# Optimization experiments

Measured on AMD Instinct MI355X. Metric: run time of the kernel, lower is better.

## Reference

```python
import math
import jax, jax.numpy as jnp
from jax import lax
import numpy as np


D_MODEL = 1024
BATCH = 2
SEQ = 8192
DEPTH = 4

D_MIX = D_MODEL
SSD_WIDTH = D_MIX // 2
SSD_HEADDIM = 64
SSD_HEADS = SSD_WIDTH // SSD_HEADDIM
SSD_GROUPS = 2
SSD_HEADS_PER_GROUP = SSD_HEADS // SSD_GROUPS
SSD_STATE = 128
SSD_XBC = SSD_WIDTH + 2 * SSD_GROUPS * SSD_STATE
CONV_WIDTH = 4
CHUNK = 128
ATTN_WIDTH = D_MIX - SSD_WIDTH
DIFF_HEAD_DIM = 64
DIFF_HEADS = ATTN_WIDTH // (2 * DIFF_HEAD_DIM)
DIFF_V_DIM = 2 * DIFF_HEAD_DIM
ATTN_QK = DIFF_HEADS * 2 * DIFF_HEAD_DIM
ATTN_V = DIFF_HEADS * DIFF_V_DIM
Q_BLOCK = 128
ROPE_THETA = 10000.0
D_FF = -(-(8 * D_MODEL) // (3 * 256)) * 256
IN_SPLITS = (SSD_WIDTH, SSD_XBC, SSD_HEADS, ATTN_QK, ATTN_QK, ATTN_V)
D_IN_PROJ = SSD_WIDTH + SSD_XBC + SSD_HEADS + 2 * ATTN_QK + ATTN_V
ALPHA = (2 * DEPTH) ** 0.25
BETA = (8 * DEPTH) ** -0.25
N_MOD = 6
EPS = 1e-5


def layer_norm(x, g, b):
    xf = x.astype(jnp.float32)
    mu = jnp.mean(xf, -1, keepdims=True)
    var = jnp.mean(jnp.square(xf - mu), -1, keepdims=True)
    return ((xf - mu) * lax.rsqrt(var + EPS) * g + b).astype(x.dtype)


def rms_norm(x, g):
    xf = x.astype(jnp.float32)
    return (xf * lax.rsqrt(jnp.mean(xf * xf, -1, keepdims=True) + EPS) * g).astype(x.dtype)


def rope_tables(seq, dim):
    inv = 1.0 / (ROPE_THETA ** (jnp.arange(0, dim, 2, dtype=jnp.float32) / dim))
    ang = jnp.arange(seq, dtype=jnp.float32)[:, None] * inv[None, :]
    ang = jnp.concatenate([ang, ang], -1)
    return jnp.cos(ang), jnp.sin(ang)


def apply_rope(x, cos, sin):
    half = x.shape[-1] // 2
    rot = jnp.concatenate([-x[..., half:], x[..., :half]], -1)
    shape = (1, cos.shape[0]) + (1,) * (x.ndim - 3) + (cos.shape[1],)
    return x * cos.reshape(shape) + rot * sin.reshape(shape)


def causal_depthwise_conv(u, w, b):
    k = w.shape[0]
    out = lax.conv_general_dilated(
        u, w[:, None, :].astype(u.dtype), window_strides=(1,), padding=((k - 1, 0),),
        dimension_numbers=('NWC', 'WIO', 'NWC'), feature_group_count=u.shape[-1])
    return out + b


def segsum_exp(a):
    cs = jnp.cumsum(a, -1)
    n = a.shape[-1]
    diff = cs[..., :, None] - cs[..., None, :]
    mask = jnp.tril(jnp.ones((n, n), dtype=bool))
    return jnp.exp(jnp.where(mask, diff, -jnp.inf))


def ssd_chunked(xs, a, bm, cm):
    f32 = jnp.float32
    xs, a, bm, cm = xs.astype(f32), a.astype(f32), bm.astype(f32), cm.astype(f32)
    b, s, g, e, p = xs.shape
    n = bm.shape[-1]
    c = s // CHUNK
    xs = xs.reshape(b, c, CHUNK, g, e, p)
    bm = bm.reshape(b, c, CHUNK, g, n)
    cm = cm.reshape(b, c, CHUNK, g, n)
    a = a.reshape(b, c, CHUNK, g, e).transpose(0, 3, 4, 1, 2)
    a_cs = jnp.cumsum(a, -1)
    lmat = segsum_exp(a)
    cb = jnp.einsum('bclgn,bcsgn->bgcls', cm, bm)
    y_diag = jnp.einsum('bgcls,bgecls,bcsgep->bclgep', cb, lmat, xs)
    decay_states = jnp.exp(a_cs[..., -1:] - a_cs)
    states = jnp.einsum('bclgn,bgecl,bclgep->bcgepn', bm, decay_states, xs)
    chunk_decay = jnp.exp(a_cs[..., -1])

    def step(h, inp):
        st, dec = inp
        return dec[..., None, None] * h + st, h

    h0 = jnp.zeros((b, g, e, p, n), f32)
    _, prev = lax.scan(step, h0, (states.transpose(1, 0, 2, 3, 4, 5),
                                  chunk_decay.transpose(3, 0, 1, 2)))
    prev = prev.transpose(1, 0, 2, 3, 4, 5)
    y_off = jnp.einsum('bclgn,bcgepn,bgecl->bclgep', cm, prev, jnp.exp(a_cs))
    return (y_diag + y_off).reshape(b, s, g, e, p)


def diff_attention(q, k, v, lam):
    b, s, nh, _, d = q.shape
    nblk = s // Q_BLOCK
    qb = q.reshape(b, nblk, Q_BLOCK, nh, 2, d).transpose(1, 0, 2, 3, 4, 5)
    key_pos = jnp.arange(s)

    def block(args):
        qi, i = args
        scores = jnp.einsum('bqhmd,bkhmd->bhmqk', qi, k, preferred_element_type=jnp.float32)
        q_pos = i * Q_BLOCK + jnp.arange(Q_BLOCK)
        mask = key_pos[None, :] <= q_pos[:, None]
        prob = jax.nn.softmax(jnp.where(mask, scores, -jnp.inf), axis=-1)
        w = prob[:, :, 0] - lam * prob[:, :, 1]
        return jnp.einsum('bhqk,bkhv->bqhv', w.astype(v.dtype), v)

    out = lax.map(block, (qb, jnp.arange(nblk)))
    return out.transpose(1, 0, 2, 3, 4).reshape(b, s, nh, v.shape[-1])


def hybrid_mixer(h, w_in, conv_w, conv_b, dt_bias, a_log, d_skip, ssd_norm_w,
                 lam_qk, attn_norm_w, w_out, lambda_init, cos, sin):
    b, s, _ = h.shape
    proj = h @ w_in
    offs = np.cumsum(IN_SPLITS)[:-1].tolist()
    z, xbc, dt, q, k, v = jnp.split(proj, offs, axis=-1)

    xbc = jax.nn.silu(causal_depthwise_conv(xbc, conv_w, conv_b))
    xs, bm, cm = jnp.split(xbc, [SSD_WIDTH, SSD_WIDTH + SSD_GROUPS * SSD_STATE], axis=-1)
    xs = xs.reshape(b, s, SSD_GROUPS, SSD_HEADS_PER_GROUP, SSD_HEADDIM)
    bm = bm.reshape(b, s, SSD_GROUPS, SSD_STATE)
    cm = cm.reshape(b, s, SSD_GROUPS, SSD_STATE)
    dt = jax.nn.softplus(dt.astype(jnp.float32) + dt_bias.astype(jnp.float32))
    dt = dt.reshape(b, s, SSD_GROUPS, SSD_HEADS_PER_GROUP)
    a_head = -jnp.exp(a_log.astype(jnp.float32)).reshape(SSD_GROUPS, SSD_HEADS_PER_GROUP)
    y = ssd_chunked(xs * dt[..., None], a_head * dt, bm, cm)
    y = y + d_skip.reshape(SSD_GROUPS, SSD_HEADS_PER_GROUP)[:, :, None] * xs
    y = y.reshape(b, s, SSD_WIDTH) * jax.nn.silu(z.astype(jnp.float32))
    y = rms_norm(y.reshape(b, s, SSD_GROUPS, SSD_WIDTH // SSD_GROUPS),
                 ssd_norm_w.reshape(SSD_GROUPS, SSD_WIDTH // SSD_GROUPS))
    y_ssd = y.reshape(b, s, SSD_WIDTH).astype(h.dtype)

    q = q.reshape(b, s, DIFF_HEADS, 2, DIFF_HEAD_DIM)
    k = k.reshape(b, s, DIFF_HEADS, 2, DIFF_HEAD_DIM)
    v = v.reshape(b, s, DIFF_HEADS, DIFF_V_DIM)
    q = (apply_rope(q, cos, sin) * (DIFF_HEAD_DIM ** -0.5)).astype(h.dtype)
    k = apply_rope(k, cos, sin).astype(h.dtype)
    lq = lam_qk.astype(jnp.float32)
    lam = jnp.exp(jnp.sum(lq[0] * lq[1])) - jnp.exp(jnp.sum(lq[2] * lq[3])) + lambda_init
    o = diff_attention(q, k, v, lam)
    o = rms_norm(o, attn_norm_w) * (1.0 - lambda_init)
    y_attn = o.reshape(b, s, ATTN_WIDTH).astype(h.dtype)

    return jnp.concatenate([y_ssd, y_attn], axis=-1) @ w_out


def swiglu(h, w_gate_up, w_down):
    g, u = jnp.split(h @ w_gate_up, 2, axis=-1)
    return (jax.nn.silu(g) * u) @ w_down


def setup_inputs(seed: int = 0) -> dict:
    key = jax.random.key(seed)
    ks = jax.random.split(key, 22)
    f32 = jnp.float32
    L = DEPTH

    def nrm(k, shape, scale):
        return jax.random.normal(k, shape, f32) * scale

    x = nrm(ks[0], (BATCH, SEQ, D_MODEL), 1.0)
    c = nrm(ks[1], (BATCH, D_MODEL), 1.0)
    w_mod = nrm(ks[2], (L, D_MODEL, N_MOD * D_MODEL), 0.01)
    b_mod = nrm(ks[3], (L, N_MOD * D_MODEL), 0.01)
    w_in = nrm(ks[4], (L, D_MODEL, D_IN_PROJ), D_MODEL ** -0.5)
    conv_w = nrm(ks[5], (L, CONV_WIDTH, SSD_XBC), CONV_WIDTH ** -0.5)
    conv_b = nrm(ks[6], (L, SSD_XBC), 0.02)
    dt0 = jnp.exp(jax.random.uniform(ks[7], (L, SSD_HEADS), f32, math.log(1e-3), math.log(1e-1)))
    dt_bias = dt0 + jnp.log(-jnp.expm1(-dt0))
    a_log = jnp.log(jax.random.uniform(ks[8], (L, SSD_HEADS), f32, 1.0, 16.0))
    d_skip = 1.0 + nrm(ks[9], (L, SSD_HEADS), 0.02)
    ssd_norm_w = 1.0 + nrm(ks[10], (L, SSD_WIDTH), 0.02)
    lam_qk = nrm(ks[11], (L, 4, DIFF_HEAD_DIM), 0.1)
    attn_norm_w = 1.0 + nrm(ks[12], (L, DIFF_V_DIM), 0.02)
    w_out = nrm(ks[13], (L, D_MIX, D_MODEL), BETA * D_MIX ** -0.5)
    ln1_g = 1.0 + nrm(ks[14], (L, D_MODEL), 0.02)
    ln1_b = nrm(ks[15], (L, D_MODEL), 0.02)
    w_gate_up = nrm(ks[16], (L, D_MODEL, 2 * D_FF), D_MODEL ** -0.5)
    w_down = nrm(ks[17], (L, D_FF, D_MODEL), BETA * D_FF ** -0.5)
    ln2_g = 1.0 + nrm(ks[18], (L, D_MODEL), 0.02)
    ln2_b = nrm(ks[19], (L, D_MODEL), 0.02)
    return {'x': x, 'c': c, 'w_mod': w_mod, 'b_mod': b_mod, 'w_in': w_in,
            'conv_w': conv_w, 'conv_b': conv_b, 'dt_bias': dt_bias, 'a_log': a_log,
            'd_skip': d_skip, 'ssd_norm_w': ssd_norm_w, 'lam_qk': lam_qk,
            'attn_norm_w': attn_norm_w, 'w_out': w_out, 'ln1_g': ln1_g, 'ln1_b': ln1_b,
            'w_gate_up': w_gate_up, 'w_down': w_down, 'ln2_g': ln2_g, 'ln2_b': ln2_b}


def reference(x, c, w_mod, b_mod, w_in, conv_w, conv_b, dt_bias, a_log, d_skip,
              ssd_norm_w, lam_qk, attn_norm_w, w_out, ln1_g, ln1_b, w_gate_up,
              w_down, ln2_g, ln2_b):
    cos, sin = rope_tables(x.shape[1], DIFF_HEAD_DIM)
    cond = jax.nn.silu(c)
    for l in range(DEPTH):
        mod = (cond @ w_mod[l] + b_mod[l])[:, None, :]
        shift1, scale1, gate1, shift2, scale2, gate2 = jnp.split(mod, N_MOD, axis=-1)
        lambda_init = 0.8 - 0.6 * math.exp(-0.3 * l)
        h = x * (1.0 + scale1) + shift1
        y = hybrid_mixer(h, w_in[l], conv_w[l], conv_b[l], dt_bias[l], a_log[l], d_skip[l],
                         ssd_norm_w[l], lam_qk[l], attn_norm_w[l], w_out[l],
                         lambda_init, cos, sin)
        x = layer_norm(ALPHA * x + (1.0 + gate1) * y, ln1_g[l], ln1_b[l])
        h = x * (1.0 + scale2) + shift2
        y = swiglu(h, w_gate_up[l], w_down[l])
        x = layer_norm(ALPHA * x + (1.0 + gate2) * y, ln2_g[l], ln2_b[l])
    return x
```

## Files before the change

kernel.hip:

```cpp
#include <hip/hip_runtime.h>
#include <hip/hip_cooperative_groups.h>
#include <cstdio>
#include <cstdint>
namespace cg = cooperative_groups;
__device__ __forceinline__ int opaque_tid() { int t = threadIdx.x; asm volatile("" : "+v"(t)); return t; }
namespace pg8 {
#define PG8_LAS __attribute__((address_space(3)))
typedef unsigned short bf16_t;
typedef short bf16x8 __attribute__((ext_vector_type(8)));
typedef float f32x4 __attribute__((ext_vector_type(4)));
typedef unsigned u32x4 __attribute__((ext_vector_type(4)));
constexpr int BM = 256, BK = 64, HALF = 128, HTB = HALF * BK * 2  , STAGE_BYTES = 8 * HTB, NXCD = 8, WGM = 8;

__host__ __device__ __forceinline__ int lds_byte(int r, int c) { const int st = (r >> 4) * 2 + (c >> 5), rr = r & 15, cc = c & 31, ob = rr * 64 + cc * 2; return st * 1024 + (ob ^ (((ob >> 9) & 1) << 5)); }
__host__ __device__ __forceinline__ void stage_rc(int b, int& R, int& C) { const int st = b / 1024, sb = b % 1024, swz = sb ^ (((sb >> 9) & 1) << 5); R = (st >> 1) * 16 + swz / 64; C = (st & 1) * 32 + (swz % 64) / 2; }
__host__ __device__ __forceinline__ int perm32(int rho) { const int n = rho >> 4, i = rho & 15; return 8 * (i >> 2) + 4 * n + (i & 3); }

struct Unit { int pm, pn; };
struct Gemm { const bf16_t* A; const bf16_t* Bt; int M, N, K; };

struct StaticOrder {
    int nM, nN, nwg, G, c;
    __host__ __device__ void init(int M, int N, int G_, int c_) { nM = M / BM; nN = N / BM; nwg = nM * nN; G = G_; c = c_; }
    __host__ __device__ bool next(int i, Unit& u) const {
// ... 390 lines not shown
    KRD(GL,3); GAPB(o[1]=__builtin_amdgcn_mfma_f32_32x32x16_bf16(PAF(2),VFR(6),o[1],0,0,0), C1,4); \
    GAPB(o[0]=__builtin_amdgcn_mfma_f32_32x32x16_bf16(PAF(3),VFR(3),o[0],0,0,0), C1,8); \
    GAPB(o[1]=__builtin_amdgcn_mfma_f32_32x32x16_bf16(PAF(3),VFR(7),o[1],0,0,0), C1,12); \
    }while(0)
  int t=1;
  #undef CMASK
  #define CMASK(P0,P1,t) do{}while(0)
  for(;t+5<NT;t+=2){
    STEP(pB0,pB1,pA0,pA1,t,true,true,true);     WAIT_BAR(2); RESC(); ROT();
    STEP(pA0,pA1,pB0,pB1,t+1,true,true,true);   WAIT_BAR(2); RESC(); ROT();
  }
  #undef CMASK
  #define CMASK(P0,P1,t) do{int jb_=(t)-(NT-4); if(jb_>=0)cmask(P0,P1,jb_,qrel,hi);}while(0)
  #define ENDW(tt) do{ if((tt)+3<NT){WAIT_BAR(2);} else if((tt)+2<NT){WAIT_BAR(1);} else {WAIT_BAR(0);} }while(0)
  for(;t+1<NT;t+=2){
    STEP(pB0,pB1,pA0,pA1,t,(t+3<NT),(t+1<NT),(t+1<NT));       ENDW(t);   RESC(); ROT();
    STEP(pA0,pA1,pB0,pB1,t+1,(t+4<NT),(t+2<NT),(t+2<NT));     ENDW(t+1); RESC(); ROT();
  }
  STEP(pB0,pB1,pA0,pA1,NT-1,false,false,false); RESC();
  { float sacc=pB0[0]+pB0[1]; _Pragma("unroll") for(int r=2;r<16;++r)sacc+=pB0[r]; _Pragma("unroll") for(int r=0;r<16;++r)sacc+=pB1[r]; l_reg+=sacc;
    pw0=(u32x4){PKW(pB0,0),PKW(pB0,2),PKW(pB0,4),PKW(pB0,6)};pw1=(u32x4){PKW(pB0,8),PKW(pB0,10),PKW(pB0,12),PKW(pB0,14)};pw2=(u32x4){PKW(pB1,0),PKW(pB1,2),PKW(pB1,4),PKW(pB1,6)};pw3=(u32x4){PKW(pB1,8),PKW(pB1,10),PKW(pB1,12),PKW(pB1,14)};
    SBAR(); pv(o,vb0+sl_cur,PAF(0),PAF(1),PAF(2),PAF(3)); }
  #undef PKW
  #undef PAF
  #undef VFR
  #undef PIN
  #undef MX3
  #undef GAPA
  #undef GAPB
  #undef EX
  #undef VRD
  #undef KRD
  #undef STEP
  #undef ENDW
  {auto rr=__builtin_amdgcn_permlane32_swap(__float_as_uint(l_reg),__float_as_uint(l_reg),false,false);l_reg=__uint_as_float(rr[0])+__uint_as_float(rr[1]);}
  if(hi==0)wsf[32+r32]=l_reg;asm volatile("s_waitcnt lgkmcnt(0)":::"memory");
  float rli[16];
  #pragma unroll
  for(int r=0;r<16;++r)rli[r]=__builtin_amdgcn_rcpf(wsf[32+crow(r,hi)]);
  bf16*Ow=O+(rowbase+q0+wid*QBLK)*PO;
  { bf16*stg=(bf16*)(shm+LDS_OST)+wid*2048;
    #pragma unroll
    for(int r=0;r<16;++r){const int orow=crow(r,hi);
      #pragma unroll
      for(int d0=0;d0<2;++d0)stg[orow*64+d0*32+r32]=__float2bfloat16(o[d0][r]*rli[r]);}
    asm volatile("s_waitcnt lgkmcnt(0)":::"memory");
    #pragma unroll
    for(int i=0;i<4;++i){const int row=i*8+(lane>>3),ch=lane&7; const u32x4 v=*(const u32x4*)(stg+row*64+ch*8); ATTN_STORE16(Ow+(long)row*PO+ch*8,v);} }
  asm volatile("s_waitcnt lgkmcnt(0)\n\ts_barrier":::"memory");
  #undef DMA_K
  #undef DMA_V
  #undef CMASK
  #undef START
  #undef RESC
  #undef ROT
}
constexpr int ATTN_LDS_BYTES=LDS_BYTES;
struct AttnTensors { const bf16* Q; const bf16* K; const bf16* V; bf16* O; };
struct AttnUnit { int bh; int qb; };
struct StaticOrder {
  int vcu;
  __device__ __forceinline__ explicit StaticOrder(int grid,int block):vcu((block%8)*(grid/8)+block/8){}
  __device__ __forceinline__ bool next(int i,AttnUnit&u)const{ if(i>=4)return false; const int s=vcu&7; u.bh=vcu>>3; u.qb=(i==0)?s:(i==1)?15-s:(i==2)?16+s:31-s; return true; }
  __device__ __forceinline__ void a_ready(const AttnUnit&)const{}
  __device__ __forceinline__ void done(const AttnUnit&)const{}
};
template<class Sched,int THRL=8> __device__ __forceinline__ void attn_phase(char*lds,const AttnTensors&T,const Sched&S){
  AttnUnit u;
  for(int i=0;S.next(i,u);++i){ S.a_ready(u); {const int vh=u.bh%NHEAD,hh=vh>>2,mm=(vh>>1)&1,vv=vh&1; attn_unit<THRL>(u.bh/NHEAD,u.qb,T.Q+hh*128+mm*64,T.K+hh*128+mm*64,T.V+hh*128+vv*64,T.O+hh*256+mm*128+vv*64,lds);} S.done(u); }
}
#undef SBAR
#undef WAIT_BAR
}
constexpr int NWAVES = 8, NTHR = 512;
#ifndef DEPTH_
#define DEPTH_ 4
#endif
constexpr int BATCH = 2, SEQ = 8192, DM_ = 1024, DEPTH = DEPTH_, MROWS = BATCH * SEQ;
constexpr int NPROJ = 3328;
constexpr int C_Z = 0, C_X = 512, C_B = 1024, C_C = 1280, C_Q = 1536, C_K = 2048, C_V = 2560, C_DT = 3072;
constexpr int DINP = 3080, DFF = 2816, NGU = 5632, NMOD = 6144;
constexpr float LN_EPS = 1e-5f, ALPHA = 1.681792830507429f;
constexpr size_t MiB = 1u << 20;
constexpr size_t WS_MOD = 1 * MiB, WS_DEC = 1 * MiB + 256 * 1024, WS_ROPE = 2 * MiB;
constexpr size_t WS_WIN = 4 * MiB, WS_WOUT = 30 * MiB, WS_WGU = 38 * MiB, WS_WDN = 82 * MiB;
constexpr size_t WS_PROJ = 104 * MiB;
constexpr size_t WS_H = 208 * MiB;
constexpr size_t WS_OATT = 240 * MiB, WS_YCAT = 272 * MiB;
constexpr size_t WS_YSSD = 304 * MiB, WS_END = 320 * MiB;
constexpr size_t WIN_L = (size_t)NPROJ * 1024, WOUT_L = (size_t)1024 * 1024, WGU_L = (size_t)NGU * 1024, WDN_L = (size_t)1024 * DFF;
constexpr int RING_BYTES = 131072;
constexpr int LDS_BYTES = 155648;
#define GAS __attribute__((address_space(1)))
#define LAS __attribute__((address_space(3)))
typedef unsigned short bf16;
typedef unsigned v4u __attribute__((ext_vector_type(4)));
typedef unsigned v2u __attribute__((ext_vector_type(2)));
typedef float f32x4 __attribute__((ext_vector_type(4)));
typedef short bf16x8 __attribute__((ext_vector_type(8)));
#define LDS_WAIT() asm volatile("s_waitcnt lgkmcnt(0)" ::: "memory")
__device__ __forceinline__ unsigned f2bf(float f) { unsigned u = __builtin_bit_cast(unsigned, f); return (u + 0x7fffu + ((u >> 16) & 1u)) >> 16; }
__device__ __forceinline__ unsigned pk2(float lo, float hi) { return f2bf(lo) | (f2bf(hi) << 16); }
__device__ __forceinline__ float bflo(unsigned w) { return __builtin_bit_cast(float, w << 16); }
__device__ __forceinline__ float bfhi(unsigned w) { return __builtin_bit_cast(float, w & 0xffff0000u); }
__device__ __forceinline__ float bf1(bf16 h) { return __builtin_bit_cast(float, (unsigned)h << 16); }
__device__ __forceinline__ float wave_sum(float v) {
#pragma unroll
    for (int o = 1; o < 64; o <<= 1) v += __shfl_xor(v, o);
    return v;
}
__device__ __forceinline__ float silu_f(float x) { return x / (1.f + __expf(-x)); }
__device__ __forceinline__ float softplus_f(float x) { return x > 20.f ? x : log1pf(__expf(x)); }

struct Args { const float* in[20]; float* out; unsigned char* ws; };

template <int MAP> __device__ __forceinline__ int colmap(int n) {
    if (MAP == 0) return n;
    if (MAP == 1) {
        if (n < C_Q) return n;
        if (n < C_V) { const int i = n - C_Q, blk = i >> 6, pos = i & 63; return 1544 + blk * 64 + (pos >> 1) + 32 * (pos & 1); }
        if (n < C_DT) return 2568 + (n - C_V);
        if (n < C_DT + 8) return 1536 + (n - C_DT);
        return -1;
    }
    return (n >> 1) + DFF * (n & 1);
}
template <int MAP> __device__ __forceinline__ void transpose_item(const float* W, int K, int Nsrc, int Ndst, bf16* WT, LAS float* scr, int item, int lane) {
    const int nblk = Ndst / 32, kb = item / nblk, nb = item % nblk, k0 = 64 * kb, n0 = 32 * nb;
    const int sc = colmap<MAP>(n0 + (lane & 31));
#pragma unroll 8
    for (int i = 0; i < 32; ++i) { const int kk = 2 * i + (lane >> 5); scr[kk * 33 + (lane & 31)] = sc >= 0 ? W[(size_t)(k0 + kk) * Nsrc + sc] : 0.f; }
    LDS_WAIT(); asm volatile("" ::: "memory");
    const int c = lane & 7;
#pragma unroll
    for (int j = 0; j < 4; ++j) { const int n = (lane >> 3) + 8 * j; const LAS float* s = scr + (8 * c) * 33 + n;
        v4u o; o.x = pk2(s[0 * 33], s[1 * 33]); o.y = pk2(s[2 * 33], s[3 * 33]); o.z = pk2(s[4 * 33], s[5 * 33]); o.w = pk2(s[6 * 33], s[7 * 33]);
        *(v4u*)(WT + (size_t)(n0 + n) * K + k0 + 8 * c) = o; }
    LDS_WAIT(); asm volatile("" ::: "memory");
}
__device__ __forceinline__ void p0_weights(const Args& a, LAS unsigned char* lds, int gw, int NGW, int wave, int lane) {
    LAS float* scr = (LAS float*)(lds + wave * 16384);
    constexpr int I_IN = (1024 / 64) * (NPROJ / 32), I_OUT = (1024 / 64) * (1024 / 32), I_GU = (1024 / 64) * (NGU / 32), I_DN = (DFF / 64) * (1024 / 32);
    constexpr int PER_L = I_IN + I_OUT + I_GU + I_DN;
    unsigned char* ws = a.ws;
    for (int it = gw; it < DEPTH * PER_L; it += NGW) {
        const int l = it / PER_L; int r = it % PER_L;
        if (r < I_IN) { transpose_item<1>(a.in[4] + (size_t)l * 1024 * DINP, 1024, DINP, NPROJ, (bf16*)(ws + WS_WIN) + l * WIN_L, scr, r, lane); continue; } r -= I_IN;
        if (r < I_OUT) { transpose_item<0>(a.in[13] + (size_t)l * 1024 * 1024, 1024, 1024, 1024, (bf16*)(ws + WS_WOUT) + l * WOUT_L, scr, r, lane); continue; } r -= I_OUT;
        if (r < I_GU) { transpose_item<2>(a.in[16] + (size_t)l * 1024 * NGU, 1024, NGU, NGU, (bf16*)(ws + WS_WGU) + l * WGU_L, scr, r, lane); continue; } r -= I_GU;
        transpose_item<0>(a.in[17] + (size_t)l * DFF * 1024, DFF, 1024, 1024, (bf16*)(ws + WS_WDN) + l * WDN_L, scr, r, lane);
    }
}
__device__ __forceinline__ void p0_mod(const Args& a, LAS unsigned char* lds, int vcu, int G, int tid) {
    LAS float* sc = (LAS float*)lds;
    LAS float* red = sc + 2048;
    const float* c = a.in[1];
    for (int i = tid; i < 2048; i += NTHR) sc[i] = silu_f(c[i]);
    __syncthreads();
    float* mod = (float*)(a.ws + WS_MOD);
    const int col = tid & 63, ks = tid >> 6;
    for (int it = vcu; it < DEPTH * (NMOD / 64); it += G) {
        const int l = it / (NMOD / 64), n0 = (it % (NMOD / 64)) * 64;
        const float* W = a.in[2] + (size_t)l * 1024 * NMOD + n0 + col;
        float a0 = 0.f, a1 = 0.f;
#pragma unroll 8
        for (int k = ks * 128; k < ks * 128 + 128; ++k) { const float w = W[(size_t)k * NMOD]; a0 += sc[k] * w; a1 += sc[1024 + k] * w; }
        red[(ks * 64 + col) * 2] = a0; red[(ks * 64 + col) * 2 + 1] = a1;
        __syncthreads();
        if (tid < 128) { const int cc = tid & 63, b = tid >> 6; float s = 0.f;
#pragma unroll
            for (int q = 0; q < 8; ++q) s += red[(q * 64 + cc) * 2 + b];
            mod[((size_t)l * 2 + b) * NMOD + n0 + cc] = s + a.in[3][(size_t)l * NMOD + n0 + cc]; }
        __syncthreads();
    }
}
__device__ __forceinline__ void p0_rope(const Args& a, int gtid, int NT) {
    float* rope = (float*)(a.ws + WS_ROPE);
    for (int i = gtid; i < SEQ * 32; i += NT) {
        const int t = i >> 5, j = i & 31;
        double inv = 1.0; for (int q = 0; q < j; ++q) inv *= 0.7498942093324559;
        const float invf = (float)inv; const float ang = (float)t * invf;
        double r = (double)ang; const double kq = __builtin_rint(r * 0.15915494309189535); r = r - kq * 6.283185307179586;
        const double r2 = r * r;
        double s = 1.0, cc = 1.0;
#pragma unroll
        for (int n = 12; n >= 1; --n) { s = 1.0 - s * r2 / (double)((2 * n) * (2 * n + 1)); cc = 1.0 - cc * r2 / (double)((2 * n - 1) * (2 * n)); }
        rope[2 * i] = (float)cc; rope[2 * i + 1] = (float)(s * r);
    }
}
__device__ __forceinline__ void p0_h0(const Args& a, int gw, int NGW, int lane) {
    const float* mod = (const float*)(a.ws + WS_MOD);
    bf16* H = (bf16*)(a.ws + WS_H);
    for (int m = gw; m < MROWS; m += NGW) {
        const int b = m >> 13; const float* mb = mod + (size_t)b * NMOD;
        const f32x4* xr = (const f32x4*)(a.in[0] + (size_t)m * 1024) + lane;
// ... 166 lines not shown
        const int cg8 = tid & 31, ts = tid >> 5, isC = cg8 >> 4, cgi = cg8 & 15;
        float v[8][8]; conv_tile<8>(v, P, (isC ? C_C : C_B) + g * 128 + cgi * 8, row0 + ts * 8, t0 + ts * 8, cw, cb);
#pragma unroll
        for (int i = 0; i < 8; ++i) { v4u o; o.x = pk2(v[i][0], v[i][1]); o.y = pk2(v[i][2], v[i][3]); o.z = pk2(v[i][4], v[i][5]); o.w = pk2(v[i][6], v[i][7]);
            *(LAS v4u*)(lds + (isC ? L_C : L_B) + (ts * 8 + i) * SPB + cgi * 16) = o; }
    }
    __syncthreads();
    const int fr = lane & 15, fq = lane >> 4;
    f32x4 cbm[8];
#pragma unroll
    for (int j = 0; j < 8; ++j) cbm[j] = (f32x4){0.f, 0.f, 0.f, 0.f};
#pragma unroll
    for (int ks = 0; ks < 4; ++ks) {
        const bf16x8 af = ldfrag(lds + L_C, wave * 16 + fr, ks * 32 + fq * 8);
#pragma unroll
        for (int j = 0; j < 8; ++j) { const bf16x8 bfr = ldfrag(lds + L_B, j * 16 + fr, ks * 32 + fq * 8); cbm[j] = __builtin_amdgcn_mfma_f32_16x16x32_bf16(af, bfr, cbm[j], 0, 0, 0); }
    }
    for (int e = 0; e < 4; ++e) {
        const int h = g * 4 + e;
        __syncthreads();
        {
            const int cg8 = tid & 7, ts = tid >> 3;
            float v[2][8]; conv_tile<2>(v, P, C_X + g * 256 + e * 64 + cg8 * 8, row0 + ts * 2, t0 + ts * 2, cw, cb);
#pragma unroll
            for (int cc = 0; cc < 8; ++cc) *(LAS unsigned*)(lds + L_XT + (cg8 * 8 + cc) * SPB + ts * 4) = pk2(v[0][cc], v[1][cc]);
        }
        {
            const float* ST = (const float*)(a.ws + WS_H) + ((size_t)((b * 64 + c) * 8 + h)) * 8192;
            const int p = tid >> 3, n0 = (tid & 7) * 16;
            const f32x4 s0 = *(const f32x4*)(ST + p * 128 + n0), s1 = *(const f32x4*)(ST + p * 128 + n0 + 4), s2 = *(const f32x4*)(ST + p * 128 + n0 + 8), s3 = *(const f32x4*)(ST + p * 128 + n0 + 12);
            v4u o0, o1; o0.x = pk2(s0.x, s0.y); o0.y = pk2(s0.z, s0.w); o0.z = pk2(s1.x, s1.y); o0.w = pk2(s1.z, s1.w); o1.x = pk2(s2.x, s2.y); o1.y = pk2(s2.z, s2.w); o1.z = pk2(s3.x, s3.y); o1.w = pk2(s3.z, s3.w);
            *(LAS v4u*)(lds + L_PV + p * SPB + n0 * 2) = o0; *(LAS v4u*)(lds + L_PV + p * SPB + n0 * 2 + 16) = o1;
        }
        {
            const float dsk = a.in[9][l * 8 + h];
#pragma unroll
            for (int r = 0; r < 4; ++r) { const int ll = wave * 16 + fq * 4 + r; const float al = acs[e * 128 + ll];
#pragma unroll
                for (int j = 0; j < 8; ++j) { const int s = j * 16 + fr;
                    float mv = 0.f;
                    if (s <= ll) { mv = cbm[j][r] * __expf(al - acs[e * 128 + s]) * dtv[e * 128 + s]; if (s == ll) mv += dsk; }
                    *(LAS bf16*)(lds + L_M + ll * SPB + s * 2) = (bf16)f2bf(mv); } }
        }
        __syncthreads();
        f32x4 y1[4], y2[4];
#pragma unroll
        for (int j = 0; j < 4; ++j) { y1[j] = (f32x4){0.f, 0.f, 0.f, 0.f}; y2[j] = y1[j]; }
#pragma unroll
        for (int ks = 0; ks < 4; ++ks) {
            const bf16x8 am = ldfrag(lds + L_M, wave * 16 + fr, ks * 32 + fq * 8), ac = ldfrag(lds + L_C, wave * 16 + fr, ks * 32 + fq * 8);
#pragma unroll
            for (int j = 0; j < 4; ++j) { const bf16x8 bx = ldfrag(lds + L_XT, j * 16 + fr, ks * 32 + fq * 8), bp = ldfrag(lds + L_PV, j * 16 + fr, ks * 32 + fq * 8);
                y1[j] = __builtin_amdgcn_mfma_f32_16x16x32_bf16(am, bx, y1[j], 0, 0, 0); y2[j] = __builtin_amdgcn_mfma_f32_16x16x32_bf16(ac, bp, y2[j], 0, 0, 0); }
        }
#pragma unroll
        for (int r = 0; r < 4; ++r) { const int ll = wave * 16 + fq * 4 + r; const float ea = __expf(acs[e * 128 + ll]);
#pragma unroll
            for (int j = 0; j < 4; ++j) { const int ch = g * 256 + e * 64 + j * 16 + fr;
                const float z = bf1(P[(row0 + ll) * NPROJ + C_Z + ch]);
                const float y = (y1[j][r] + ea * y2[j][r]) * silu_f(z);
                YS[(row0 + ll) * 512 + ch] = (bf16)f2bf(y); } }
    }
    __syncthreads();
}
struct AttnSched {
    int G, bx, vcu;
    __device__ __forceinline__ bool next(int i, attn_body::AttnUnit& u) const {
        if (G == 256) { if (i >= 4) return false; const int s = vcu & 7; u.bh = vcu >> 3; u.qb = (i == 0) ? s : (i == 1) ? 15 - s : (i == 2) ? 16 + s : 31 - s; return true; }
        const int idx = bx + i * G; if (idx >= 1024) return false; u.bh = idx & 31; u.qb = 31 - (idx >> 5); return true;
    }
    __device__ __forceinline__ void a_ready(const attn_body::AttnUnit&) const {}
    __device__ __forceinline__ void done(const attn_body::AttnUnit&) const {}
};

#define PH_BEGIN { int tid = opaque_tid(); const int lane = tid & 63, wave = __builtin_amdgcn_readfirstlane(tid >> 6); \
    int bx = blockIdx.x, G = gridDim.x; unsigned long long wsi_ = (unsigned long long)a.ws; asm volatile("" : "+s"(bx), "+s"(G), "+s"(wsi_)); unsigned char* ws = (unsigned char*)(__attribute__((address_space(1))) unsigned char*)wsi_; \
    const int vcu = (G % 8 == 0) ? (bx % 8) * (G / 8) + bx / 8 : bx; const int NGW = G * NWAVES, NTT = G * NTHR, gw = vcu * NWAVES + wave, gtid = bx * NTHR + tid; \
    (void)lane; (void)wave; (void)vcu; (void)NGW; (void)NTT; (void)gw; (void)gtid; (void)ws;
#define PH_END }
__global__ void __launch_bounds__(NTHR, 2) fwd_kernel(Args a) {
    extern __shared__ __attribute__((aligned(16))) unsigned char lds_raw[];
    cg::grid_group grid = cg::this_grid();
    LAS unsigned char* lds = (LAS unsigned char*)lds_raw;

    PH_BEGIN
        p0_mod(a, lds, bx, G, tid);
        p0_rope(a, gtid, NTT);
        p0_weights(a, lds, gw, NGW, wave, lane);
    PH_END
    grid.sync();
    PH_BEGIN p0_h0(a, gw, NGW, lane); PH_END
    grid.sync();

#pragma unroll 1
    for (int l = 0; l < DEPTH; ++l) {
#ifndef NO_G1
        PH_BEGIN
            pg8::Gemm g{(const bf16*)(ws + WS_H), (const bf16*)(ws + WS_WIN) + l * WIN_L, MROWS, NPROJ, 1024}; pg8::StaticOrder S; S.init(MROWS, NPROJ, G, bx);
            pg8::EpiInProj E{(bf16*)(ws + WS_PROJ), NPROJ, (const float*)(ws + WS_ROPE), attn_body::C2};
            pg8::gemm_phase<pg8::EpiInProj, pg8::StaticOrder, true, true>(lds, g, S, E);
        PH_END
#endif
        grid.sync();
#ifndef NO_S1
        PH_BEGIN for (int u = bx; u < 256; u += G) ssd_states_unit(a, l, lds, u, tid, wave, lane); PH_END
#endif
        grid.sync();
        PH_BEGIN ssd_scan(a, gtid, NTT); PH_END
        grid.sync();
#ifndef NO_S3
        PH_BEGIN for (int u = bx; u < 256; u += G) ssd_out_unit(a, l, lds, u, tid, wave, lane); PH_END
#endif
#ifndef NO_ATT
        PH_BEGIN
            const attn_body::AttnTensors AT{(const attn_body::bf16*)(ws + WS_PROJ) + C_Q, (const attn_body::bf16*)(ws + WS_PROJ) + C_K, (const attn_body::bf16*)(ws + WS_PROJ) + C_V, (attn_body::bf16*)(ws + WS_OATT)};
            const AttnSched S{G, bx, vcu};
            attn_body::attn_phase<AttnSched>((char*)lds_raw, AT, S);
        PH_END
#endif
        grid.sync();
        PH_BEGIN finalize_pass(a, l, gw, NGW, lane); PH_END
        grid.sync();
#ifndef NO_G2
        PH_BEGIN
            pg8::Gemm g{(const bf16*)(ws + WS_YCAT), (const bf16*)(ws + WS_WOUT) + l * WOUT_L, MROWS, 1024, 1024}; pg8::StaticOrder S; S.init(MROWS, 1024, G, bx);
            pg8::EpiF32 E{(float*)(ws + WS_PROJ), 1024};
            pg8::gemm_phase<pg8::EpiF32, pg8::StaticOrder, true, true>(lds, g, S, E);
        PH_END
#endif
        grid.sync();
        PH_BEGIN
            const float* modl = (const float*)(ws + WS_MOD) + (size_t)l * 2 * NMOD;
            ln_pass(l == 0 ? a.in[0] : a.out, (const float*)(ws + WS_PROJ), a.out, (bf16*)(ws + WS_H), modl + 2 * 1024, a.in[14] + l * 1024, a.in[15] + l * 1024, modl + 3 * 1024, modl + 4 * 1024, gw, NGW, lane);
        PH_END
        grid.sync();
#ifndef NO_G3
        PH_BEGIN
            pg8::Gemm g{(const bf16*)(ws + WS_H), (const bf16*)(ws + WS_WGU) + l * WGU_L, MROWS, NGU, 1024}; pg8::StaticOrder S; S.init(MROWS, NGU, G, bx);
            pg8::EpiSwiGLU E{(bf16*)(ws + WS_PROJ), DFF};
            pg8::gemm_phase<pg8::EpiSwiGLU, pg8::StaticOrder, true, true>(lds, g, S, E);
        PH_END
#endif
        grid.sync();
#ifndef NO_G4
        PH_BEGIN
            pg8::Gemm g{(const bf16*)(ws + WS_PROJ), (const bf16*)(ws + WS_WDN) + l * WDN_L, MROWS, 1024, DFF}; pg8::StaticOrder S; S.init(MROWS, 1024, G, bx);
            pg8::EpiF32 E{(float*)(ws + WS_OATT), 1024};
            pg8::gemm_phase<pg8::EpiF32, pg8::StaticOrder, true, true>(lds, g, S, E);
        PH_END
#endif
        grid.sync();
        PH_BEGIN
            const float* modl = (const float*)(ws + WS_MOD) + (size_t)l * 2 * NMOD;
            const bool last = (l == DEPTH - 1); const float* modn = modl + 2 * NMOD;
            ln_pass(a.out, (const float*)(ws + WS_OATT), a.out, (bf16*)(ws + WS_H), modl + 5 * 1024, a.in[18] + l * 1024, a.in[19] + l * 1024, last ? nullptr : modn, last ? nullptr : modn + 1024, gw, NGW, lane);
        PH_END
        grid.sync();
    }
}

extern "C" void kernel_launch(void* const* d_in, const int* in_sizes, int n_in, void* d_out, int out_size, void* d_ws, size_t ws_size, hipStream_t stream) {
    static int grid = 0;
    if (grid == 0) {
        if (n_in != 20 || in_sizes[0] != MROWS * 1024 || out_size != MROWS * 1024 || ws_size < WS_END) { fprintf(stderr, "kernel_launch: unexpected shapes / workspace (n_in %d, ws %zu)\n", n_in, ws_size); grid = -1; return; }
        int dev = 0, cus = 0, per_cu = 0;
        if (hipGetDevice(&dev) != hipSuccess || hipDeviceGetAttribute(&cus, hipDeviceAttributeMultiprocessorCount, dev) != hipSuccess) { grid = -1; return; }
        if (hipFuncSetAttribute((const void*)fwd_kernel, hipFuncAttributeMaxDynamicSharedMemorySize, LDS_BYTES) != hipSuccess) { fprintf(stderr, "kernel_launch: hipFuncSetAttribute failed\n"); grid = -1; return; }
        if (hipOccupancyMaxActiveBlocksPerMultiprocessor(&per_cu, (const void*)fwd_kernel, NTHR, LDS_BYTES) != hipSuccess || per_cu < 1) { fprintf(stderr, "kernel_launch: occupancy query says %d\n", per_cu); per_cu = 1; }
        (void)hipGetLastError();
        grid = cus;
    }
    if (grid < 0) return;
    Args a{};
    for (int i = 0; i < 20; ++i) a.in[i] = (const float*)d_in[i];
    a.out = (float*)d_out; a.ws = (unsigned char*)d_ws;
    void* args[] = {&a};
    hipError_t e = hipLaunchCooperativeKernel((const void*)fwd_kernel, dim3(grid), dim3(NTHR), args, LDS_BYTES, stream);
    if (e != hipSuccess) fprintf(stderr, "cooperative launch failed: %s (grid %d)\n", hipGetErrorString(e), grid);
}
```

Before: 5.144 ms.

## Replace cooperative grid syncs with a hierarchical per-XCD atomic barrier

Swaps most cg grid.sync calls for a custom two-level barrier. Workgroups first arrive on a per-XCD counter, then one representative per XCD arrives on a top-level counter, with generation counters released through relaxed agent-scope atomics and explicit fences. The aim is to cut grid-wide barrier latency and cross-die contention across the roughly 40 barriers in the persistent kernel. It adds a hipMemsetAsync of a control region before every launch, spin loops with a timeout escape, and a risk of ordering or visibility bugs.

New measurement: 4.302 ms. 16.4% less time.

```diff
diff --git a/kernel.hip b/kernel.hip
--- a/kernel.hip
+++ b/kernel.hip
@@ -496,6 +496,7 @@
 constexpr int DINP = 3080, DFF = 2816, NGU = 5632, NMOD = 6144;
 constexpr float LN_EPS = 1e-5f, ALPHA = 1.681792830507429f;
 constexpr size_t MiB = 1u << 20;
+constexpr size_t WS_CTL = 0, CTL_ZERO_BYTES = 65536;
 constexpr size_t WS_MOD = 1 * MiB, WS_DEC = 1 * MiB + 256 * 1024, WS_ROPE = 2 * MiB;
 constexpr size_t WS_WIN = 4 * MiB, WS_WOUT = 30 * MiB, WS_WGU = 38 * MiB, WS_WDN = 82 * MiB;
 constexpr size_t WS_PROJ = 104 * MiB;
@@ -505,6 +506,7 @@
 constexpr size_t WIN_L = (size_t)NPROJ * 1024, WOUT_L = (size_t)1024 * 1024, WGU_L = (size_t)NGU * 1024, WDN_L = (size_t)1024 * DFF;
 constexpr int RING_BYTES = 131072;
 constexpr int LDS_BYTES = 155648;
+constexpr int MISC_OFF = LDS_BYTES - 64;
 #define GAS __attribute__((address_space(1)))
 #define LAS __attribute__((address_space(3)))
 typedef unsigned short bf16;
@@ -525,6 +527,75 @@
 }
 __device__ __forceinline__ float silu_f(float x) { return x / (1.f + __expf(-x)); }
 __device__ __forceinline__ float softplus_f(float x) { return x > 20.f ? x : log1pf(__expf(x)); }
+
+#define RLX_AGENT __ATOMIC_RELAXED, __HIP_MEMORY_SCOPE_AGENT
+#define XB_TMO      128
+#define XB_XCNT(j)  (256  + 64 * (j))
+#define XB_XSUB(j)  (1280 + 64 * (j))
+#define XB_XGEN(j)  (2304 + 64 * (j))
+#define XB_TOP      3328
+#define XB_TOPGEN   3392
+#define XCD_BAR_WORDS 3456
+#define XB_SPIN_CAP (1u << 18)
+
+__device__ __forceinline__ unsigned xb_ld(unsigned* p)              { return __hip_atomic_load(p, __ATOMIC_RELAXED, __HIP_MEMORY_SCOPE_AGENT); }
+__device__ __forceinline__ unsigned xb_add(unsigned* p, unsigned v) { return __hip_atomic_fetch_add(p, v, __ATOMIC_RELAXED, __HIP_MEMORY_SCOPE_AGENT); }
+__device__ __forceinline__ unsigned xb_xcc_id() { return (unsigned)__builtin_amdgcn_s_getreg((3 << 11) | 20) & 0xFu; }
+#define XB_SPIN(cond, bar) do { unsigned _sp = 0; while (cond) { __builtin_amdgcn_s_sleep(1); \
+    if ((++_sp & 255u) == 0u) { if (xb_ld(&(bar)[XB_TMO])) break; if (_sp > XB_SPIN_CAP) { atomicAdd(&(bar)[XB_TMO], 1u); break; } } } } while (0)
+
+struct XcdBarrier {
+    unsigned* bar; unsigned x;
+    volatile LAS unsigned* st;
+};
+
+__device__ __forceinline__ XcdBarrier xcd_barrier_post(unsigned* bar, volatile LAS unsigned* st) {
+    XcdBarrier b; b.bar = bar; b.x = xb_xcc_id(); b.st = st;
+    if (threadIdx.x == 0) (void)xb_add(&bar[XB_XCNT(b.x)], 1u);
+    return b;
+}
+__device__ __forceinline__ void xcd_barrier_complete(unsigned* bar, unsigned x, unsigned& nloc, unsigned& nx) {
+    const unsigned G = gridDim.x * gridDim.y * gridDim.z;
+    unsigned sum, cnt, mine, sp = 0u;
+    for (;;) {
+        sum = 0u; cnt = 0u; mine = 0u;
+#pragma unroll
+        for (unsigned j = 0; j < 16; ++j) { const unsigned c = xb_ld(&bar[XB_XCNT(j)]); sum += c; cnt += (c > 0u) ? 1u : 0u; mine = (j == x) ? c : mine; }
+        if (sum == G) break;
+        __builtin_amdgcn_s_sleep(1);
+        if ((++sp & 255u) == 0u) { if (xb_ld(&bar[XB_TMO])) break; if (sp > XB_SPIN_CAP) { atomicAdd(&bar[XB_TMO], 1u); break; } }
+    }
+    nloc = mine > 0u ? mine : 1u; nx = cnt > 0u ? cnt : 1u;
+}
+
+__device__ __forceinline__ void xcd_barrier(const XcdBarrier& b) {
+    asm volatile("s_waitcnt vmcnt(0)" ::: "memory");
+    __syncthreads();
+    if (threadIdx.x == 0) {
+        unsigned* bar = b.bar;
+        __builtin_amdgcn_s_waitcnt(0);
+        unsigned nloc = b.st[0], nx = b.st[1];
+        if (nloc == 0u) { xcd_barrier_complete(bar, b.x, nloc, nx); b.st[0] = nloc; b.st[1] = nx; }
+        const unsigned old = xb_add(&bar[XB_XSUB(b.x)], 1u);
+        const unsigned gen = old / nloc;
+        if (old + 1u == (gen + 1u) * nloc) {
+            __builtin_amdgcn_fence(__ATOMIC_RELEASE, "agent");
+            asm volatile("s_waitcnt vmcnt(0)" ::: "memory");
+            const unsigned og = xb_add(&bar[XB_TOP], 1u);
+            const unsigned tg = og / nx;
+            if (og + 1u == (tg + 1u) * nx) xb_add(&bar[XB_TOPGEN], 1u);
+            else XB_SPIN(xb_ld(&bar[XB_TOPGEN]) == tg, bar);
+            __builtin_amdgcn_fence(__ATOMIC_ACQUIRE, "agent");
+            xb_add(&bar[XB_XGEN(b.x)], 1u);
+            asm volatile("s_waitcnt vmcnt(0)" ::: "memory");
+        } else {
+            XB_SPIN(xb_ld(&bar[XB_XGEN(b.x)]) == gen, bar);
+            __builtin_amdgcn_fence(__ATOMIC_ACQUIRE, "agent");
+            asm volatile("s_waitcnt vmcnt(0)" ::: "memory");
+        }
+    }
+    __syncthreads();
+}
 
 struct Args { const float* in[20]; float* out; unsigned char* ws; };
 
@@ -857,6 +928,10 @@
     extern __shared__ __attribute__((aligned(16))) unsigned char lds_raw[];
     cg::grid_group grid = cg::this_grid();
     LAS unsigned char* lds = (LAS unsigned char*)lds_raw;
+    if (threadIdx.x < 16) ((LAS unsigned*)(lds + MISC_OFF))[threadIdx.x] = 0u;
+    __syncthreads();
+    XcdBarrier bar = xcd_barrier_post((unsigned*)(a.ws + WS_CTL) + 256, (volatile LAS unsigned*)(lds + MISC_OFF));
+#define GSYNC() xcd_barrier(bar)
 
     PH_BEGIN
         p0_mod(a, lds, bx, G, tid);
@@ -865,7 +940,7 @@
     PH_END
     grid.sync();
     PH_BEGIN p0_h0(a, gw, NGW, lane); PH_END
-    grid.sync();
+    GSYNC();
 
 #pragma unroll 1
     for (int l = 0; l < DEPTH; ++l) {
@@ -876,13 +951,13 @@
             pg8::gemm_phase<pg8::EpiInProj, pg8::StaticOrder, true, true>(lds, g, S, E);
         PH_END
 #endif
-        grid.sync();
+        GSYNC();
 #ifndef NO_S1
         PH_BEGIN for (int u = bx; u < 256; u += G) ssd_states_unit(a, l, lds, u, tid, wave, lane); PH_END
 #endif
-        grid.sync();
+        GSYNC();
         PH_BEGIN ssd_scan(a, gtid, NTT); PH_END
-        grid.sync();
+        GSYNC();
 #ifndef NO_S3
         PH_BEGIN for (int u = bx; u < 256; u += G) ssd_out_unit(a, l, lds, u, tid, wave, lane); PH_END
 #endif
@@ -893,9 +968,9 @@
             attn_body::attn_phase<AttnSched>((char*)lds_raw, AT, S);
         PH_END
 #endif
-        grid.sync();
+        GSYNC();
         PH_BEGIN finalize_pass(a, l, gw, NGW, lane); PH_END
-        grid.sync();
+        GSYNC();
 #ifndef NO_G2
         PH_BEGIN
             pg8::Gemm g{(const bf16*)(ws + WS_YCAT), (const bf16*)(ws + WS_WOUT) + l * WOUT_L, MROWS, 1024, 1024}; pg8::StaticOrder S; S.init(MROWS, 1024, G, bx);
@@ -903,12 +978,12 @@
             pg8::gemm_phase<pg8::EpiF32, pg8::StaticOrder, true, true>(lds, g, S, E);
         PH_END
 #endif
-        grid.sync();
+        GSYNC();
         PH_BEGIN
             const float* modl = (const float*)(ws + WS_MOD) + (size_t)l * 2 * NMOD;
             ln_pass(l == 0 ? a.in[0] : a.out, (const float*)(ws + WS_PROJ), a.out, (bf16*)(ws + WS_H), modl + 2 * 1024, a.in[14] + l * 1024, a.in[15] + l * 1024, modl + 3 * 1024, modl + 4 * 1024, gw, NGW, lane);
         PH_END
-        grid.sync();
+        GSYNC();
 #ifndef NO_G3
         PH_BEGIN
             pg8::Gemm g{(const bf16*)(ws + WS_H), (const bf16*)(ws + WS_WGU) + l * WGU_L, MROWS, NGU, 1024}; pg8::StaticOrder S; S.init(MROWS, NGU, G, bx);
@@ -916,7 +991,7 @@
             pg8::gemm_phase<pg8::EpiSwiGLU, pg8::StaticOrder, true, true>(lds, g, S, E);
         PH_END
 #endif
-        grid.sync();
+        GSYNC();
 #ifndef NO_G4
         PH_BEGIN
             pg8::Gemm g{(const bf16*)(ws + WS_PROJ), (const bf16*)(ws + WS_WDN) + l * WDN_L, MROWS, 1024, DFF}; pg8::StaticOrder S; S.init(MROWS, 1024, G, bx);
@@ -924,13 +999,13 @@
             pg8::gemm_phase<pg8::EpiF32, pg8::StaticOrder, true, true>(lds, g, S, E);
         PH_END
 #endif
-        grid.sync();
+        GSYNC();
         PH_BEGIN
             const float* modl = (const float*)(ws + WS_MOD) + (size_t)l * 2 * NMOD;
             const bool last = (l == DEPTH - 1); const float* modn = modl + 2 * NMOD;
             ln_pass(a.out, (const float*)(ws + WS_OATT), a.out, (bf16*)(ws + WS_H), modl + 5 * 1024, a.in[18] + l * 1024, a.in[19] + l * 1024, last ? nullptr : modn, last ? nullptr : modn + 1024, gw, NGW, lane);
         PH_END
-        grid.sync();
+        GSYNC();
     }
 }
 
@@ -946,6 +1021,7 @@
         grid = cus;
     }
     if (grid < 0) return;
+    if (hipMemsetAsync((char*)d_ws + WS_CTL, 0, CTL_ZERO_BYTES, stream) != hipSuccess) { fprintf(stderr, "kernel_launch: memset failed\n"); return; }
     Args a{};
     for (int i = 0; i < 20; ++i) a.in[i] = (const float*)d_in[i];
     a.out = (float*)d_out; a.ws = (unsigned char*)d_ws;
```
